# Performance work log

Measured on AMD Instinct MI355X. Metric: run time of the kernel, lower is better.

The kernel has to match this reference:

```python
import jax, jax.numpy as jnp
from jax import lax

D_MODEL = 1024
BATCH = 32
SEQ = 256
DEPTH = 2
DEC_BATCH = 8
DEC_SEQ = 1024
PAST_LEN = 256

GRID_W = 64
Q_BLOCK = 128
CHUNK = 128
HEAD_DIM = 64
ATTN_W = D_MODEL // 2
N_HEADS = ATTN_W // HEAD_DIM
N_KV_HEADS = N_HEADS // 4
KV_W = N_KV_HEADS * HEAD_DIM
LRU_W = D_MODEL // 4
LRU_BLOCKS = 4
LRU_BW = LRU_W // LRU_BLOCKS
CONV_W = 4
RG_C = 8.0
MLP_W = D_MODEL // 4
MLP_GROUPS = 4
MLP_GW = MLP_W // MLP_GROUPS
MIX_W = ATTN_W + LRU_W + MLP_W
IN_W = ATTN_W + 2 * KV_W + 2 * LRU_W + 2 * MLP_W
SPLITS = (ATTN_W, ATTN_W + KV_W, ATTN_W + 2 * KV_W,
          ATTN_W + 2 * KV_W + LRU_W, ATTN_W + 2 * KV_W + 2 * LRU_W)
D_FF = 4 * D_MODEL
ROPE_THETA = 10000.0
ALPHA = (2 * DEPTH) ** 0.25
BETA = (8 * DEPTH) ** -0.25
EPS = 1e-6


def _layernorm(x, g, b):
    xf = x.astype(jnp.float32)
    mu = jnp.mean(xf, -1, keepdims=True)
    var = jnp.mean(jnp.square(xf - mu), -1, keepdims=True)
    return ((xf - mu) * lax.rsqrt(var + EPS) * g + b).astype(x.dtype)


def _rmsnorm(x, g):
    xf = x.astype(jnp.float32)
    return (xf * lax.rsqrt(jnp.mean(xf * xf, -1, keepdims=True) + EPS) * g).astype(x.dtype)


def _axial_rope(x):
    L = x.shape[1]
    rows = L // GRID_W
    pos_row = jnp.repeat(jnp.arange(rows), GRID_W).astype(jnp.float32)
    pos_col = jnp.tile(jnp.arange(GRID_W), rows).astype(jnp.float32)
    n_f = HEAD_DIM // 4
    inv = ROPE_THETA ** (-jnp.arange(n_f, dtype=jnp.float32) / n_f)
    ang = jnp.concatenate([pos_row[:, None] * inv, pos_col[:, None] * inv], -1)
    cos = jnp.cos(ang)[None, :, None, :]
    sin = jnp.sin(ang)[None, :, None, :]
    x1 = x[..., 0::2].astype(jnp.float32)
    x2 = x[..., 1::2].astype(jnp.float32)
    o = jnp.stack([x1 * cos - x2 * sin, x1 * sin + x2 * cos], -1)
    return o.reshape(x.shape).astype(x.dtype)


def _block_attention(q, k, v):
    B, Lq = q.shape[:2]
    G = N_HEADS // N_KV_HEADS
    nb = Lq // Q_BLOCK
    qb = q.reshape(B, nb, Q_BLOCK, N_KV_HEADS, G, HEAD_DIM).transpose(1, 0, 2, 3, 4, 5)
    scale = HEAD_DIM ** -0.5

    def one_block(qblk):
        s = jnp.einsum('bqkgd,btkd->bkgqt', qblk, k).astype(jnp.float32) * scale
        p = jax.nn.softmax(s, axis=-1).astype(v.dtype)
        return jnp.einsum('bkgqt,btkd->bqkgd', p, v)

    o = lax.map(one_block, qb)
    return o.transpose(1, 0, 2, 3, 4, 5).reshape(B, Lq, ATTN_W)


def _dwconv(x, w, b):
    L = x.shape[1]
    left = (CONV_W - 1) // 2
    right = CONV_W - 1 - left
    xp = jnp.pad(x, ((0, 0), (left, right), (0, 0)))
    return sum(xp[:, j:j + L] * w[j] for j in range(CONV_W)) + b


def _rglru_dir(x, wa, ba, wx, bx, lam, h0):
    B, L, _ = x.shape
    xb = x.reshape(B, L, LRU_BLOCKS, LRU_BW)
    r = jax.nn.sigmoid((jnp.einsum('blnc,ncd->blnd', xb, wa).reshape(B, L, LRU_W) + ba).astype(jnp.float32))
    i = jax.nn.sigmoid((jnp.einsum('blnc,ncd->blnd', xb, wx).reshape(B, L, LRU_W) + bx).astype(jnp.float32))
    log_a = -RG_C * jax.nn.softplus(-lam.astype(jnp.float32)) * r
    a = jnp.exp(log_a)
    u = jnp.sqrt(-jnp.expm1(2.0 * log_a)) * i * x.astype(jnp.float32)

    def combine(e1, e2):
        a1, b1 = e1
        a2, b2 = e2
        return a1 * a2, a2 * b1 + b2

    A, Bc = lax.associative_scan(combine, (a, u), axis=1)
    h = A * h0.astype(jnp.float32)[:, None, :] + Bc
    return h, h[:, -1]


def _rglru_bidir(x, lp, h0):
    hf, sf = _rglru_dir(x, lp['wa'][0], lp['ba'][0], lp['wx'][0], lp['bx'][0], lp['lam'][0], h0[:, 0])
    hb, sb = _rglru_dir(jnp.flip(x, 1), lp['wa'][1], lp['ba'][1], lp['wx'][1], lp['bx'][1],
                        lp['lam'][1], h0[:, 1])
    y = (hf + jnp.flip(hb, 1)).astype(x.dtype)
    return y, jnp.stack([sf, sb], 1).astype(x.dtype)


def _chunk_gmlp(zm, lp):
    z = jax.nn.gelu(zm)
    u, v = z[..., :MLP_W], z[..., MLP_W:]
    v = _layernorm(v, lp['mlp_g'], lp['mlp_b'])
    B, L, _ = v.shape
    vb = v.reshape(B, L // CHUNK, CHUNK, MLP_GROUPS, MLP_GW)
    s = jnp.einsum('gpq,bnqgc->bnpgc', lp['ws'], vb) + lp['bs'].T[None, None, :, :, None]
    return u * s.reshape(B, L, MLP_W)


def _mixer(h, lp, ctx):
    B, L, _ = h.shape
    z = h @ lp['w_in']
    q, k, v, xr, gr, zm = jnp.split(z, SPLITS, axis=-1)
    q = _rmsnorm(q.reshape(B, L, N_HEADS, HEAD_DIM), lp['q_g'])
    k = _rmsnorm(k.reshape(B, L, N_KV_HEADS, HEAD_DIM), lp['k_g'])
    v = v.reshape(B, L, N_KV_HEADS, HEAD_DIM)
    if ctx is None:
        attn = _block_attention(q, k, v)
        h0 = jnp.zeros((B, 2, LRU_W), h.dtype)
    else:
        ck, cv, cs = ctx
        keys = jnp.concatenate([ck, _axial_rope(k)], axis=1)
        vals = jnp.concatenate([cv, v], axis=1)
        attn = _block_attention(_axial_rope(q), keys, vals)
        h0 = cs
    xc = _dwconv(xr, lp['conv_w'], lp['conv_b'])
    y_lru, s_fin = _rglru_bidir(xc, lp, h0)
    y_lru = y_lru * jax.nn.gelu(gr)
    y_mlp = _chunk_gmlp(zm, lp)
    out = jnp.concatenate([attn, y_lru, y_mlp], axis=-1) @ lp['w_out']
    return out, k, v, s_fin


def _layer(x, mod, lp, ctx):
    sh1, sc1, g1, sh2, sc2, g2 = jnp.split(mod, 6, axis=-1)
    out, k, v, s = _mixer(x * (1 + sc1) + sh1, lp, ctx)
    x = _layernorm(ALPHA * x + g1 * out, lp['ln1_g'], lp['ln1_b'])
    hff = x * (1 + sc2) + sh2
    f = jnp.square(jax.nn.relu(hff @ lp['w_ff1'] + lp['b_ff1'])) @ lp['w_ff2'] + lp['b_ff2']
    x = _layernorm(ALPHA * x + g2 * f, lp['ln2_g'], lp['ln2_b'])
    return x, k, v, s


def setup_inputs(seed: int = 0) -> dict:
    key = jax.random.key(seed)
    ks = jax.random.split(key, 40)
    nrm = lambda i, shape, s: jax.random.normal(ks[i], shape, jnp.float32) * s
    a8 = jax.random.uniform(ks[20], (DEPTH, 2, LRU_W), jnp.float32, 0.9, 0.999)
    sig = a8 ** (1.0 / RG_C)
    lam = jnp.log(sig) - jnp.log1p(-sig)
    return {
        "x_prompt": nrm(0, (BATCH, SEQ, D_MODEL), 1.0),
        "x_sample": nrm(1, (DEC_BATCH, DEC_SEQ, D_MODEL), 1.0),
        "c": nrm(2, (DEC_BATCH, D_MODEL), 1.0),
        "cache_k": nrm(3, (DEC_BATCH, DEPTH, PAST_LEN, N_KV_HEADS, HEAD_DIM), 1.0),
        "cache_v": nrm(4, (DEC_BATCH, DEPTH, PAST_LEN, N_KV_HEADS, HEAD_DIM), 1.0),
        "state_lru": nrm(5, (DEC_BATCH, DEPTH, 2, LRU_W), 0.5),
        "c_ctx": nrm(6, (D_MODEL,), 1.0),
        "w_ada": nrm(7, (DEPTH, D_MODEL, 6 * D_MODEL), 0.5 * D_MODEL ** -0.5),
        "b_ada": nrm(8, (DEPTH, 6 * D_MODEL), 0.02),
        "w_in": nrm(9, (DEPTH, D_MODEL, IN_W), D_MODEL ** -0.5),
        "q_norm_g": 1.0 + nrm(10, (DEPTH, HEAD_DIM), 0.02),
        "k_norm_g": 1.0 + nrm(11, (DEPTH, HEAD_DIM), 0.02),
        "conv_w": nrm(12, (DEPTH, CONV_W, LRU_W), CONV_W ** -0.5),
        "conv_b": nrm(13, (DEPTH, LRU_W), 0.02),
        "lru_wa": nrm(14, (DEPTH, 2, LRU_BLOCKS, LRU_BW, LRU_BW), LRU_BW ** -0.5),
        "lru_ba": nrm(15, (DEPTH, 2, LRU_W), 0.02),
        "lru_wx": nrm(16, (DEPTH, 2, LRU_BLOCKS, LRU_BW, LRU_BW), LRU_BW ** -0.5),
        "lru_bx": nrm(17, (DEPTH, 2, LRU_W), 0.02),
        "lru_lam": lam,
        "mlp_norm_g": 1.0 + nrm(18, (DEPTH, MLP_W), 0.02),
        "mlp_norm_b": nrm(19, (DEPTH, MLP_W), 0.02),
        "mlp_ws": nrm(21, (DEPTH, MLP_GROUPS, CHUNK, CHUNK), 0.5 * CHUNK ** -0.5),
        "mlp_bs": 1.0 + nrm(22, (DEPTH, MLP_GROUPS, CHUNK), 0.02),
        "w_out": nrm(23, (DEPTH, MIX_W, D_MODEL), BETA * MIX_W ** -0.5),
        "ln1_g": 1.0 + nrm(24, (DEPTH, D_MODEL), 0.02),
        "ln1_b": nrm(25, (DEPTH, D_MODEL), 0.02),
        "w_ff1": nrm(26, (DEPTH, D_MODEL, D_FF), D_MODEL ** -0.5),
        "b_ff1": nrm(27, (DEPTH, D_FF), 0.02),
        "w_ff2": nrm(28, (DEPTH, D_FF, D_MODEL), BETA * D_FF ** -0.5),
        "b_ff2": nrm(29, (DEPTH, D_MODEL), 0.02),
        "ln2_g": 1.0 + nrm(30, (DEPTH, D_MODEL), 0.02),
        "ln2_b": nrm(31, (DEPTH, D_MODEL), 0.02),
    }


def reference(x_prompt, x_sample, c, cache_k, cache_v, state_lru, c_ctx, w_ada, b_ada, w_in,
              q_norm_g, k_norm_g, conv_w, conv_b, lru_wa, lru_ba, lru_wx, lru_bx, lru_lam,
              mlp_norm_g, mlp_norm_b, mlp_ws, mlp_bs, w_out, ln1_g, ln1_b, w_ff1, b_ff1,
              w_ff2, b_ff2, ln2_g, ln2_b):
    y_prompt = x_prompt
    y_sample = x_sample
    new_k, new_v, new_s = [], [], []
    for l in range(DEPTH):
        lp = dict(w_in=w_in[l], q_g=q_norm_g[l], k_g=k_norm_g[l], conv_w=conv_w[l], conv_b=conv_b[l],
                  wa=lru_wa[l], ba=lru_ba[l], wx=lru_wx[l], bx=lru_bx[l], lam=lru_lam[l],
                  mlp_g=mlp_norm_g[l], mlp_b=mlp_norm_b[l], ws=mlp_ws[l], bs=mlp_bs[l],
                  w_out=w_out[l], ln1_g=ln1_g[l], ln1_b=ln1_b[l], w_ff1=w_ff1[l], b_ff1=b_ff1[l],
                  w_ff2=w_ff2[l], b_ff2=b_ff2[l], ln2_g=ln2_g[l], ln2_b=ln2_b[l])
        mod_ctx = (jax.nn.silu(c_ctx) @ w_ada[l] + b_ada[l])[None, None, :]
        mod_lat = (jax.nn.silu(c) @ w_ada[l] + b_ada[l])[:, None, :]
        y_prompt, k_l, v_l, s_l = _layer(y_prompt, mod_ctx, lp, None)
        new_k.append(k_l)
        new_v.append(v_l)
        new_s.append(s_l)
        y_sample, _, _, _ = _layer(y_sample, mod_lat, lp,
                                   (cache_k[:, l], cache_v[:, l], state_lru[:, l]))
    new_cache_k = jnp.stack(new_k, axis=1)
    new_cache_v = jnp.stack(new_v, axis=1)
    new_state_lru = jnp.stack(new_s, axis=1)
    return (y_prompt, y_sample, new_cache_k, new_cache_v, new_state_lru)
```

## Files before the change

kernel.hip:

```cpp
#include <hip/hip_runtime.h>
#include <hip/hip_cooperative_groups.h>
#include <cstdio>
#include <cstdint>
namespace cg = cooperative_groups;

#ifndef MULTI_LAUNCH
#define MULTI_LAUNCH 0
#endif

typedef unsigned short bf16_t;
using bf16x8 = __attribute__((ext_vector_type(8))) short;
using f32x4 = __attribute__((ext_vector_type(4))) float;
#define DEV __device__ __forceinline__
#define VTID ((int)(threadIdx.x & 255))
#define VBID ((int)(blockIdx.x * 2 + (threadIdx.x >> 8)))
#define VNB ((int)(gridDim.x * 2))

constexpr int MT = 16384;
constexpr int NPHASE = 18;
constexpr size_t OFF_YK = 16777216, OFF_YV = OFF_YK + 2097152, OFF_ST = OFF_YV + 2097152;
constexpr float ALPHA = 1.41421356237f;
constexpr float QSCALE = 0.125f * 1.4426950408889634f;
constexpr int SMEM_BYTES = 131072;

// ... 53 lines not shown
}
DEV void transpose_w(const float* __restrict__ W, bf16_t* __restrict__ Wt, int K, int N, int tk, int tn, char* smem) {
  transpose_tile(W + (size_t)(tk * 64) * N + tn * 64, Wt + (size_t)(tn * 64) * K + tk * 64, N, K, smem);
}

DEV void tr_desc(const Params& p, int t, const float*& src, int& lds_, bf16_t*& dst, int& ldd) {
  if (t < 2 * 2768) {
    const int l = t / 2768, r = t % 2768;
    const float* W; bf16_t* Wt; int K, N, tk, tn;
    if (r < 448) { W = p.w_in + (size_t)l * 1024 * 1792; Wt = p.wt_in + (size_t)l * 1792 * 1024; K = 1024; N = 1792; tk = r / 28; tn = r % 28; }
    else if (r < 704) { const int i = r - 448; W = p.w_out + (size_t)l * 1024 * 1024; Wt = p.wt_out + (size_t)l * 1024 * 1024; K = 1024; N = 1024; tk = i / 16; tn = i % 16; }
    else if (r < 1728) { const int i = r - 704; W = p.w_ff1 + (size_t)l * 1024 * 4096; Wt = p.wt_ff1 + (size_t)l * 4096 * 1024; K = 1024; N = 4096; tk = i / 64; tn = i % 64; }
    else if (r < 2752) { const int i = r - 1728; W = p.w_ff2 + (size_t)l * 4096 * 1024; Wt = p.wt_ff2 + (size_t)l * 1024 * 4096; K = 4096; N = 1024; tk = i / 16; tn = i % 16; }
    else {
      const int idx = r - 2752, dir = idx >> 3, blk = (idx >> 1) & 3, mat = idx & 1;
      src = (mat == 0 ? p.lru_wa : p.lru_wx) + (size_t)(((l * 2 + dir) * 4 + blk)) * 4096; lds_ = 64;
      dst = p.wt_lru + (size_t)((((l * 2 + dir) * 4 + blk) * 2 + mat)) * 4096; ldd = 64; return;
    }
    src = W + (size_t)(tk * 64) * N + tn * 64; lds_ = N; dst = Wt + (size_t)(tn * 64) * K + tk * 64; ldd = K;
  } else {
    const int j = t - 2 * 2768, tt = j & 3, kvh = (j >> 2) & 1, l = (j >> 3) & 1, b = j >> 4;
    src = p.cache_v + ((size_t)(b * 2 + l) * 256 + tt * 64) * 128 + kvh * 64; lds_ = 128;
    dst = p.vt_lat + ((size_t)((l * 8 + b) * 2 + kvh) * 64) * 1280 + tt * 64; ldd = 1280;
  }
}

DEV int tr_map(int list, int idx) {
  if (list == 0) return idx < 448 ? idx : (idx < 464 ? 2752 + (idx - 448) : (idx < 480 ? 5520 + (idx - 464) : 5536 + (idx - 480)));
  return idx < 2304 ? 448 + idx : 2768 + (idx - 2304);
}
DEV void transpose_all(const Params& p, char* smem, int list, int hb, int nhb) {
  const int NTR = list == 0 ? 608 : 5056;
  float* T = (float*)smem;
  const int tid = VTID, kr = tid >> 4, n4 = (tid & 15) * 4;
  int t = hb;
  if (t >= NTR) return;
  const float* src; bf16_t* dst; int lds_, ldd;
  tr_desc(p, tr_map(list, t), src, lds_, dst, ldd);
  float4 cur[4];
#pragma unroll
  for (int i = 0; i < 4; ++i) cur[i] = *(const float4*)(src + (size_t)(kr + 16 * i) * lds_ + n4);
  while (t < NTR) {
    const int tn = t + nhb;
    const float* nsrc = src; bf16_t* ndst = dst; int nlds = lds_, nldd = ldd;
    float4 nxt[4];
    if (tn < NTR) {
      tr_desc(p, tr_map(list, tn), nsrc, nlds, ndst, nldd);
#pragma unroll
      for (int i = 0; i < 4; ++i) nxt[i] = *(const float4*)(nsrc + (size_t)(kr + 16 * i) * nlds + n4);
    }
#pragma unroll
    for (int i = 0; i < 4; ++i) {
      const int k = kr + 16 * i;
      T[k * 65 + n4 + 0] = cur[i].x; T[k * 65 + n4 + 1] = cur[i].y; T[k * 65 + n4 + 2] = cur[i].z; T[k * 65 + n4 + 3] = cur[i].w;
    }
    __syncthreads();
#pragma unroll
    for (int i = 0; i < 2; ++i) {
      const int n = (tid >> 3) + 32 * i, k8 = (tid & 7) * 8;
      U8 o;
#pragma unroll
      for (int j = 0; j < 4; ++j) o.w[j] = pack2(T[(k8 + 2 * j) * 65 + n], T[(k8 + 2 * j + 1) * 65 + n]);
      *(uint4*)(dst + (size_t)n * ldd + k8) = o.u;
    }
    __syncthreads();
    if (tn < NTR) {
#pragma unroll
      for (int i = 0; i < 4; ++i) cur[i] = nxt[i];
    }
    src = nsrc; dst = ndst; lds_ = nlds; ldd = nldd; t = tn;
  }
}

DEV void phase0(const Params& p, char* smem) {
  const int tid = VTID;
  const int NT0 = 192 - 128, NITEMS = 192 + 64 + 2;
  for (int it = VBID; it < NITEMS; it += VNB) {
    if (it < 192) {
      const int l = it / 96, n0 = (it % 96) * 64;
      float* s = (float*)smem;
      float* red = s + 9 * 1024;
      for (int idx = tid; idx < 9 * 1024; idx += 256) {
        int c = idx >> 10, k = idx & 1023;
        float v = (c == 0) ? p.c_ctx[k] : p.c[(c - 1) * 1024 + k];
        s[idx] = v / (1.f + __expf(-v));
      }
      __syncthreads();
      const int w = tid >> 6, lane = tid & 63, cq = lane & 15, ks = lane >> 4;
      const int kbase = (w * 4 + ks) * 64;
      float acc[9][4];
#pragma unroll
      for (int c = 0; c < 9; ++c) { acc[c][0] = 0.f; acc[c][1] = 0.f; acc[c][2] = 0.f; acc[c][3] = 0.f; }
      const float* wp = p.w_ada + ((size_t)l * 1024 + kbase) * 6144 + n0 + cq * 4;
      for (int kb = 0; kb < 64; kb += 16) {
        float4 wv[16];
#pragma unroll
        for (int j = 0; j < 16; ++j) wv[j] = *(const float4*)(wp + (size_t)(kb + j) * 6144);
#pragma unroll
        for (int j = 0; j < 16; ++j)
#pragma unroll
          for (int c = 0; c < 9; ++c) {
            const float sv = s[c * 1024 + kbase + kb + j];
            acc[c][0] += sv * wv[j].x; acc[c][1] += sv * wv[j].y; acc[c][2] += sv * wv[j].z; acc[c][3] += sv * wv[j].w;
          }
      }
#pragma unroll
      for (int c = 0; c < 9; ++c)
#pragma unroll
        for (int e = 0; e < 4; ++e) {
          float a = acc[c][e];
          a += __shfl_xor(a, 16); a += __shfl_xor(a, 32);
          if (ks == 0) red[(w * 9 + c) * 64 + cq * 4 + e] = a;
        }
      __syncthreads();
      for (int idx = tid; idx < 576; idx += 256) {
        int c = idx >> 6, nn = idx & 63;
        float v = red[(0 * 9 + c) * 64 + nn] + red[(1 * 9 + c) * 64 + nn] + red[(2 * 9 + c) * 64 + nn] + red[(3 * 9 + c) * 64 + nn] +
                  p.b_ada[l * 6144 + n0 + nn];
        p.mod[((size_t)l * 9 + c) * 6144 + n0 + nn] = v;
      }
      __syncthreads();
    } else if (it >= NT0 + 128 && it < NT0 + 192) {
      const int j = it - NT0 - 128;
#pragma unroll
      for (int i = 0; i < 4; ++i) {
        const int e = (j * 1024 + i * 256 + tid) * 8;
        const int d = e & 63, kvh = (e >> 6) & 1, t = (e >> 7) & 255, l = (e >> 15) & 1, b = e >> 16;
        const float4 a0 = *(const float4*)(p.cache_k + e), a1 = *(const float4*)(p.cache_k + e + 4);
        U8 o; o.w[0] = pack2(a0.x, a0.y); o.w[1] = pack2(a0.z, a0.w); o.w[2] = pack2(a1.x, a1.y); o.w[3] = pack2(a1.z, a1.w);
        *(uint4*)(p.kb_lat + ((size_t)((l * 8 + b) * 2 + kvh) * 1280 + t) * 64 + d) = o.u;
      }
    } else if (it >= NT0 + 192) {
      if (it == NT0 + 192)
      for (int idx = tid; idx < 1024; idx += 256) {
        int pp = idx >> 4, f = idx & 15;
        float inv = powf(10000.f, -(float)f / 16.f);
        float ang = (float)pp * inv;
        float nrev = rintf(ang * 0.15915494309189535f);
        float r = fmaf(-nrev, 6.28125f, ang);
        r = fmaf(-nrev, 0.0019353071795864769f, r);
        p.rope[idx * 2 + 0] = __cosf(r);
        p.rope[idx * 2 + 1] = __sinf(r);
      }
      if (it == NT0 + 192)
      for (int idx = tid; idx < 1024; idx += 256) {
        const float xn = -p.lru_lam[idx];
        p.cdec[idx] = -8.f * (fmaxf(xn, 0.f) + log1pf(expf(-fabsf(xn))));
      }
    }
  }
  transpose_all(p, smem, 0, VBID, VNB);
}

DEV void ln_mod_phase(const Params& p, int l, int mode) {
  const int lane = threadIdx.x & 63, w = threadIdx.x >> 6;
  const float* lg = nullptr; const float* lb = nullptr;
  if (mode == 1) { lg = p.ln2_g + (l - 1) * 1024; lb = p.ln2_b + (l - 1) * 1024; }
  else if (mode == 2) { lg = p.ln1_g + l * 1024; lb = p.ln1_b + l * 1024; }
  else if (mode == 3) { lg = p.ln2_g + l * 1024; lb = p.ln2_b + l * 1024; }
  const int shoff = (mode == 2) ? 3072 : 0;
  const int mstride = gridDim.x * 8;
  float4 nv[4];
  {
    const int m = xrow(blockIdx.x * 8 + w);
    const float* src = (mode == 0) ? ((m < 8192) ? p.x_prompt + (size_t)m * 1024 : p.x_sample + (size_t)(m - 8192) * 1024) : p.out + (size_t)m * 1024;
#pragma unroll
    for (int i = 0; i < 4; ++i) nv[i] = *(const float4*)(src + i * 256 + lane * 4);
  }
  for (int vm = blockIdx.x * 8 + w; vm < MT; vm += mstride) {
    const int m = xrow(vm);
    float4 v[4];
#pragma unroll
    for (int i = 0; i < 4; ++i) v[i] = nv[i];
    {
      const int mn = xrow((vm + mstride < MT) ? vm + mstride : vm);
      const float* src = (mode == 0) ? ((mn < 8192) ? p.x_prompt + (size_t)mn * 1024 : p.x_sample + (size_t)(mn - 8192) * 1024) : p.out + (size_t)mn * 1024;
#pragma unroll
      for (int i = 0; i < 4; ++i) nv[i] = *(const float4*)(src + i * 256 + lane * 4);
    }
    if (mode != 0) {
      float s = 0.f;
#pragma unroll
      for (int i = 0; i < 4; ++i) s += v[i].x + v[i].y + v[i].z + v[i].w;
      const float mean = wave_sum(s) * (1.f / 1024.f);
      float s2 = 0.f;
#pragma unroll
      for (int i = 0; i < 4; ++i) { float a = v[i].x - mean, b = v[i].y - mean, c = v[i].z - mean, d = v[i].w - mean; s2 += a * a + b * b + c * c + d * d; }
      const float rstd = rsqrtf(wave_sum(s2) * (1.f / 1024.f) + 1e-6f);
#pragma unroll
      for (int i = 0; i < 4; ++i) {
        float4 g = *(const float4*)(lg + i * 256 + lane * 4), b = *(const float4*)(lb + i * 256 + lane * 4);
        v[i].x = (v[i].x - mean) * rstd * g.x + b.x; v[i].y = (v[i].y - mean) * rstd * g.y + b.y;
        v[i].z = (v[i].z - mean) * rstd * g.z + b.z; v[i].w = (v[i].w - mean) * rstd * g.w + b.w;
        if (mode == 3) *(float4*)(p.out + (size_t)m * 1024 + i * 256 + lane * 4) = v[i];
      }
      if (mode != 3 && lane == 0) *(float2*)(p.rstat + (size_t)m * 2) = make_float2(mean, rstd);
    }
    if (mode != 3) {
      const float* md = p.mod + ((size_t)l * 9 + cond_of(m)) * 6144 + shoff;
#pragma unroll
      for (int i = 0; i < 4; ++i) {
        float4 sh = *(const float4*)(md + i * 256 + lane * 4), sc = *(const float4*)(md + 1024 + i * 256 + lane * 4);
        uint2 o;
        o.x = pack2(v[i].x * (1.f + sc.x) + sh.x, v[i].y * (1.f + sc.y) + sh.y);
        o.y = pack2(v[i].z * (1.f + sc.z) + sh.z, v[i].w * (1.f + sc.w) + sh.w);
        *(uint2*)(p.abuf + (size_t)m * 1024 + i * 256 + lane * 4) = o;
      }
    }
  }
}

#define LAS3 __attribute__((address_space(3)))
namespace g8 {
constexpr int BM = 256, BK = 64, HALF = 128, HTB = HALF * BK * 2, NXCD = 8, WGM = 4;
DEV int lds_byte(int r, int c) { const int st = (r >> 4) * 2 + (c >> 5), rr = r & 15, cc = c & 31, ob = rr * 64 + cc * 2; return st * 1024 + (ob ^ (((ob >> 9) & 1) << 5)); }
DEV void stage_rc(int b, int& R, int& C) { const int st = b / 1024, sb = b % 1024, swz = sb ^ (((sb >> 9) & 1) << 5); R = (st >> 1) * 16 + swz / 64; C = (st & 1) * 32 + (swz % 64) / 2; }
DEV bool unit_of(int i, int nM, int nN, int& pm, int& pn) {
  const int nwg = nM * nN;
  const long L = (long)i * gridDim.x + blockIdx.x; if (L >= nwg) return false;
  int wgid = (int)L; { const int q = nwg / NXCD, r = nwg % NXCD, xcd = wgid % NXCD, off = wgid / NXCD; wgid = (xcd < r ? xcd * (q + 1) : r * (q + 1) + (xcd - r) * q) + off; }
  const int nig = WGM * nN, gid = wgid / nig, fm = gid * WGM, gsz = (nM - fm) < WGM ? (nM - fm) : WGM;
  pm = own_panel(fm + ((wgid % nig) % gsz)); pn = (wgid % nig) / gsz; return true;
}
}

template <int EPI>
DEV void gemm_epilogue(const Params& p, int l, f32x4 (&acc)[2][2][4][2], int pm, int pn, int wr, int wc, int fr, int fq) {
  const int brow = pm * 256, bcol = pn * 256;
  const float* md = p.mod + ((size_t)l * 9 + cond_of(brow)) * 6144;
#pragma unroll
  for (int bj = 0; bj < 2; ++bj)
#pragma unroll
    for (int n = 0; n < 2; ++n) {
      const int col = bcol + bj * 128 + wc * 32 + n * 16 + fq * 4;
      float4 gate = make_float4(0.f, 0.f, 0.f, 0.f), bias = make_float4(0.f, 0.f, 0.f, 0.f);
      if (EPI == 2) gate = *(const float4*)(md + 2048 + col);
      if (EPI == 3) bias = *(const float4*)(p.b_ff1 + l * 4096 + col);
      if (EPI == 4) { gate = *(const float4*)(md + 5120 + col); bias = *(const float4*)(p.b_ff2 + l * 1024 + col); }
#pragma unroll
      for (int ai = 0; ai < 2; ++ai)
#pragma unroll
        for (int m = 0; m < 4; ++m) {
          const int row = brow + ai * 128 + wr * 64 + m * 16 + fr;
          const f32x4 v = acc[ai][bj][m][n];
          if (EPI == 1) {
            uint2 o; o.x = pack2(v[0], v[1]); o.y = pack2(v[2], v[3]);
            *(uint2*)(p.zf + (size_t)row * 1792 + col) = o;
          } else if (EPI == 2) {
            const float* xs = (l == 0) ? ((row < 8192) ? p.x_prompt + (size_t)row * 1024 : p.x_sample + (size_t)(row - 8192) * 1024) : p.out + (size_t)row * 1024;
            const float4 x = *(const float4*)(xs + col);
            *(float4*)(p.out + (size_t)row * 1024 + col) = make_float4(ALPHA * x.x + gate.x * v[0], ALPHA * x.y + gate.y * v[1], ALPHA * x.z + gate.z * v[2], ALPHA * x.w + gate.w * v[3]);
          } else if (EPI == 3) {
            const float t0 = fmaxf(v[0] + bias.x, 0.f), t1 = fmaxf(v[1] + bias.y, 0.f), t2 = fmaxf(v[2] + bias.z, 0.f), t3 = fmaxf(v[3] + bias.w, 0.f);
            uint2 o; o.x = pack2(t0 * t0, t1 * t1); o.y = pack2(t2 * t2, t3 * t3);
            *(uint2*)(p.zf + (size_t)row * 4096 + col) = o;
          } else {
            float* xo = p.out + (size_t)row * 1024 + col;
            const float4 x = *(const float4*)xo;
            *(float4*)xo = make_float4(ALPHA * x.x + gate.x * (v[0] + bias.x), ALPHA * x.y + gate.y * (v[1] + bias.y), ALPHA * x.z + gate.z * (v[2] + bias.z), ALPHA * x.w + gate.w * (v[3] + bias.w));
          }
        }
    }
}

template <int EPI>
DEV void gemm_epilogue_lnres(const Params& p, int l, f32x4 (&acc)[2][2][4][2], int pm, int pn, int wr, int wc, int fr, int fq) {
  const int brow = pm * 256, bcol = pn * 256;
  const float* md = p.mod + ((size_t)l * 9 + cond_of(brow)) * 6144;
  float mean[2][4], rstd[2][4];
  {
    const unsigned so = (unsigned)(brow + wr * 64 + fr) * 2u;
#pragma unroll
    for (int ai = 0; ai < 2; ++ai)
#pragma unroll
      for (int m = 0; m < 4; ++m) { const float2 t = *(const float2*)(p.rstat + (so + (unsigned)((ai * 128 + m * 16) * 2))); mean[ai][m] = t.x; rstd[ai][m] = t.y; }
  }
  const float* lg = (EPI == 2) ? p.ln2_g + (l - 1) * 1024 : p.ln1_g + l * 1024;
  const float* lb = (EPI == 2) ? p.ln2_b + (l - 1) * 1024 : p.ln1_b + l * 1024;
  const unsigned co = (unsigned)(bcol + wc * 32 + fq * 4);
  const unsigned ro = (unsigned)(brow + wr * 64 + fr) * 1024u + co;
#pragma unroll
  for (int bj = 0; bj < 2; ++bj)
#pragma unroll
    for (int n = 0; n < 2; ++n) {
      unsigned col = co + (unsigned)(bj * 128 + n * 16), rb = ro + (unsigned)(bj * 128 + n * 16);
      asm volatile("" : "+v"(col), "+v"(rb));
      float4 gate, bias = make_float4(0.f, 0.f, 0.f, 0.f);
      if (EPI == 2) gate = *(const float4*)(md + 2048 + col);
      else { gate = *(const float4*)(md + 5120 + col); bias = *(const float4*)(p.b_ff2 + l * 1024 + col); }
      const float4 g4 = *(const float4*)(lg + col), b4 = *(const float4*)(lb + col);
#pragma unroll
      for (int ai = 0; ai < 2; ++ai)
#pragma unroll
        for (int m = 0; m < 4; ++m) {
          float* xo = p.out + (rb + (unsigned)((ai * 128 + m * 16) * 1024));
          const float4 x = *(const float4*)xo;
          const float mu = mean[ai][m], rr = rstd[ai][m];
          const f32x4 v = acc[ai][bj][m][n];
          const float x0 = (x.x - mu) * rr * g4.x + b4.x, x1 = (x.y - mu) * rr * g4.y + b4.y, x2 = (x.z - mu) * rr * g4.z + b4.z, x3 = (x.w - mu) * rr * g4.w + b4.w;
          *(float4*)xo = make_float4(ALPHA * x0 + gate.x * (v[0] + bias.x), ALPHA * x1 + gate.y * (v[1] + bias.y), ALPHA * x2 + gate.z * (v[2] + bias.z), ALPHA * x3 + gate.w * (v[3] + bias.w));
        }
    }
}

template <int EPI>
DEV void gemm_phase(const Params& p, int l, const bf16_t* Ag, const bf16_t* Btg, int N, int K, LAS3 unsigned char* lds) {
  using namespace g8;
  const int tid = threadIdx.x, wid = __builtin_amdgcn_readfirstlane(tid >> 6), lane = tid & 63, wr = wid >> 2, wc = wid & 3, fr = lane & 15, fq = lane >> 4;
  const int nt = K / BK, nM = MT / BM, nN = N / BM;
  unsigned voff[2];
#pragma unroll
  for (int i = 0; i < 2; ++i) { int R, C; stage_rc(tid * 16 + i * 8192, R, C); voff[i] = (unsigned)(R * K + C) * 2u; }
  const size_t kstep = (size_t)(BK * 2);
  const size_t hstep = (size_t)HALF * K * 2;
  const size_t tstep = 2 * hstep;
  const unsigned ldsw = (unsigned)wid * 1024u;
  const int aoff = lds_byte(wr * 64 + fr, fq * 8), boff = lds_byte(wc * 32 + fr, fq * 8);
#define PG8_SA(b, h) (((b) * 2 + (h)) * HTB)
#define PG8_SB(b, h) ((4 + (b) * 2 + (h)) * HTB)
#define PG8_STAGE(bufoff, gbase) do { _Pragma("unroll") for (int _i = 0; _i < 2; ++_i) \
    __builtin_amdgcn_global_load_lds((const unsigned*)((const char*)(gbase) + voff[_i]), (LAS3 unsigned*)(lds + (bufoff) + ldsw + _i * 8192), 16, 0, 0); } while (0)
#define PG8_LDA(dst, b, h) do { _Pragma("unroll") for (int m = 0; m < 4; ++m) _Pragma("unroll") for (int k = 0; k < 2; ++k) dst[m][k] = *(const LAS3 bf16x8*)(lds + PG8_SA(b, h) + aoff + m * 2048 + k * 1024); } while (0)
#define PG8_LDB(dst, b, h) do { _Pragma("unroll") for (int n = 0; n < 2; ++n) _Pragma("unroll") for (int k = 0; k < 2; ++k) dst[n][k] = *(const LAS3 bf16x8*)(lds + PG8_SB(b, h) + boff + n * 2048 + k * 1024); } while (0)
#define PG8_MMA(ai, bj, At_, Bt_) do { __builtin_amdgcn_s_setprio(1); _Pragma("unroll") for (int m = 0; m < 4; ++m) _Pragma("unroll") for (int n = 0; n < 2; ++n) _Pragma("unroll") for (int k = 0; k < 2; ++k) \
    acc[ai][bj][m][n] = __builtin_amdgcn_mfma_f32_16x16x32_bf16(Bt_[n][k], At_[m][k], acc[ai][bj][m][n], 0, 0, 0); __builtin_amdgcn_s_setprio(0); } while (0)
#define PG8_WAIT_V(n) asm volatile("s_waitcnt vmcnt(" #n ")" ::: "memory")
#define PG8_WAIT_L(n) asm volatile("s_waitcnt lgkmcnt(" #n ")" ::: "memory")
#define PG8_BAR __builtin_amdgcn_s_barrier()
// ... 505 lines not shown
    float pc[15], hl[15];
#pragma unroll
    for (int i = 0; i < 15; ++i) {
      const bool act = i < k;
      const size_t e = (size_t)(ms + 64 * i + 63) * 256 + C;
      pc[i] = act ? PCf[e] : 1.f; hl[i] = act ? HLf[e] : 0.f;
    }
#pragma unroll
    for (int i = 0; i < 15; ++i) cf = pc[i] * cf + hl[i];
  }
  {
    float pc[15], hl[15];
#pragma unroll
    for (int i = 0; i < 15; ++i) {
      const int tix = nt - 1 - i;
      const bool act = tix > k;
      const size_t e = (size_t)(ms + 64 * tix) * 256 + C;
      pc[i] = act ? PCb[e] : 1.f; hl[i] = act ? HLb[e] : 0.f;
    }
#pragma unroll
    for (int i = 0; i < 15; ++i) cb = pc[i] * cb + hl[i];
  }
  float hf_last = 0.f, hb_first = 0.f;
#pragma unroll 16
  for (int t = th; t < th + 32; ++t) {
    const size_t m = m0 + t;
    const float hf = PCf[m * 256 + C] * cf + HLf[m * 256 + C];
    const float hb = PCb[m * 256 + C] * cb + HLb[m * 256 + C];
    const float g = gelu_t(bf2f(p.zf[m * 1792 + 1024 + C]));
    p.abuf[m * 1024 + 512 + C] = f2bf((hf + hb) * g);
    if (t == 0) hb_first = hb;
    if (t == 63) hf_last = hf;
  }
  if (!lat) {
    if (k == nt - 1 && th == 32) p.out[OFF_ST + ((size_t)(b * 2 + l) * 2 + 0) * 256 + C] = hf_last;
    if (k == 0 && th == 0) p.out[OFF_ST + ((size_t)(b * 2 + l) * 2 + 1) * 256 + C] = hb_first;
  }
}

DEV void mixer_phase(const Params& p, int l, char* smem_raw, char* smem) {
  {
    const int x = blockIdx.x & 7, j = blockIdx.x >> 3;
#pragma unroll 1
    for (int k = 0; k < 4; ++k) attn_item(p, l, ((k >> 1) << 9) + 64 * x + j + 32 * (k & 1), smem_raw);
  }
  {
    const int x = blockIdx.x & 7, lh = (blockIdx.x >> 3) * 2 + (threadIdx.x >> 8);
    lru_apply_item(p, l, (own_row(x, (lh >> 1) * 64) >> 6) * 2 + (lh & 1));
    gmlp_item(p, l, (own_row(x, (lh >> 2) * 128) >> 7) * 4 + (lh & 3), smem);
  }
}

DEV void prep_phase_full(const Params& p, int l, char* smem) {
  {
    const int xcd = blockIdx.x & 7, lh = (blockIdx.x >> 3) * 2 + (threadIdx.x >> 8);
#pragma unroll 1
    for (int k = 0; k < 2; ++k) { const int li = lh + 64 * k; lru_gate_item(p, l, (own_row(xcd, (li >> 2) * 64) >> 6) * 4 + (li & 3), smem); }
  }
  const int lane = threadIdx.x & 63, mstride = gridDim.x * 8;
  int vm = blockIdx.x * 8 + (threadIdx.x >> 6);
  const int coff = lane < 32 ? 512 + lane * 8 : 1536 + (lane - 32) * 8;
  uint4 n1 = *(const uint4*)(p.zf + (size_t)xrow(vm) * 1792 + coff);
  uint4 n2 = *(const uint4*)(p.zf + (size_t)xrow((vm + mstride < MT) ? vm + mstride : vm) * 1792 + coff);
  for (; vm < MT; vm += mstride) {
    const uint4 c = n1; n1 = n2;
    const int mn = xrow((vm + 2 * mstride < MT) ? vm + 2 * mstride : vm);
    n2 = *(const uint4*)(p.zf + (size_t)mn * 1792 + coff);
    prep_token_row(p, l, xrow(vm), lane, c);
  }
}


#define XB_TMO      128
#define XB_XCNT(j)  (256  + 64 * (j))
#define XB_XSUB(j)  (1280 + 64 * (j))
#define XB_XGEN(j)  (2304 + 64 * (j))
#define XB_TOP      3328
#define XB_TOPGEN   3392
#define XCD_BAR_WORDS 3456
#define XB_SPIN_CAP (1u << 18)
#define LAS __attribute__((address_space(3)))
DEV unsigned xb_ld(unsigned* p) { return __hip_atomic_load(p, __ATOMIC_RELAXED, __HIP_MEMORY_SCOPE_AGENT); }
DEV unsigned xb_add(unsigned* p, unsigned v) { return __hip_atomic_fetch_add(p, v, __ATOMIC_RELAXED, __HIP_MEMORY_SCOPE_AGENT); }
DEV unsigned xb_xcc_id() { return (unsigned)__builtin_amdgcn_s_getreg((3 << 11) | 20) & 0xFu; }
#define XB_SPIN(cond, bar) do { unsigned _sp = 0; while (cond) { __builtin_amdgcn_s_sleep(1); \
    if ((++_sp & 255u) == 0u) { if (xb_ld(&(bar)[XB_TMO])) break; if (_sp > XB_SPIN_CAP) { atomicAdd(&(bar)[XB_TMO], 1u); break; } } } } while (0)
struct XcdBarrier { unsigned* bar; unsigned x; volatile LAS unsigned* st; };
DEV XcdBarrier xcd_barrier_post(unsigned* bar, volatile LAS unsigned* st) {
  XcdBarrier b; b.bar = bar; b.x = xb_xcc_id(); b.st = st;
  if (threadIdx.x == 0) (void)xb_add(&bar[XB_XCNT(b.x)], 1u);
  return b;
}
DEV void xcd_barrier_complete(unsigned* bar, unsigned x, unsigned& nloc, unsigned& nx) {
  const unsigned G = gridDim.x * gridDim.y * gridDim.z;
  unsigned sum, cnt, mine, sp = 0u;
  for (;;) {
    sum = 0u; cnt = 0u; mine = 0u;
#pragma unroll
    for (unsigned j = 0; j < 16; ++j) { const unsigned c = xb_ld(&bar[XB_XCNT(j)]); sum += c; cnt += (c > 0u) ? 1u : 0u; mine = (j == x) ? c : mine; }
    if (sum == G) break;
    __builtin_amdgcn_s_sleep(1);
    if ((++sp & 255u) == 0u) { if (xb_ld(&bar[XB_TMO])) break; if (sp > XB_SPIN_CAP) { atomicAdd(&bar[XB_TMO], 1u); break; } }
  }
  nloc = mine > 0u ? mine : 1u; nx = cnt > 0u ? cnt : 1u;
}
DEV void xcd_barrier(const XcdBarrier& b) {
  asm volatile("s_waitcnt vmcnt(0)" ::: "memory");
  __syncthreads();
  if (threadIdx.x == 0) {
    unsigned* bar = b.bar;
    __builtin_amdgcn_s_waitcnt(0);
    unsigned nloc = b.st[0], nx = b.st[1];
    if (nloc == 0u) { xcd_barrier_complete(bar, b.x, nloc, nx); b.st[0] = nloc; b.st[1] = nx; }
    const unsigned old = xb_add(&bar[XB_XSUB(b.x)], 1u);
    const unsigned gen = old / nloc;
    if (old + 1u == (gen + 1u) * nloc) {
      __builtin_amdgcn_fence(__ATOMIC_RELEASE, "agent");
      asm volatile("s_waitcnt vmcnt(0)" ::: "memory");
      const unsigned og = xb_add(&bar[XB_TOP], 1u);
      const unsigned tg = og / nx;
      if (og + 1u == (tg + 1u) * nx) xb_add(&bar[XB_TOPGEN], 1u);
      else XB_SPIN(xb_ld(&bar[XB_TOPGEN]) == tg, bar);
      __builtin_amdgcn_fence(__ATOMIC_ACQUIRE, "agent");
      xb_add(&bar[XB_XGEN(b.x)], 1u);
      asm volatile("s_waitcnt vmcnt(0)" ::: "memory");
    } else {
      XB_SPIN(xb_ld(&bar[XB_XGEN(b.x)]) == gen, bar);
      __builtin_amdgcn_fence(__ATOMIC_ACQUIRE, "agent");
      asm volatile("s_waitcnt vmcnt(0)" ::: "memory");
    }
  }
  __syncthreads();
}

#define XB_MISMATCH 160
#define XB_WREADY 192
DEV void xcd_barrier_local(const XcdBarrier& b) {
  asm volatile("s_waitcnt vmcnt(0)" ::: "memory");
  __syncthreads();
  if (threadIdx.x == 0) {
    unsigned* bar = b.bar;
    __builtin_amdgcn_s_waitcnt(0);
    const unsigned nloc = b.st[0];
    const unsigned old = xb_add(&bar[XB_XSUB(b.x)], 1u);
    const unsigned gen = old / nloc;
    if (old + 1u == (gen + 1u) * nloc) xb_add(&bar[XB_XGEN(b.x)], 1u);
    else XB_SPIN(xb_ld(&bar[XB_XGEN(b.x)]) == gen, bar);
    __builtin_amdgcn_fence(__ATOMIC_ACQUIRE, "agent");
    asm volatile("s_waitcnt vmcnt(0)" ::: "memory");
  }
  __syncthreads();
}

#define PH(i, call) if (ph_lo <= (i) && (i) < ph_hi) { if ((i) > ph_lo) { if ((i) >= 2 && xcd_local) xcd_barrier_local(xb); else xcd_barrier(xb); } call; }
#define LAYER_REST(l, b) \
  PH(b + 1, gemm_phase<1>(p, l, p.abuf, p.wt_in + (size_t)l * 1792 * 1024, 1792, 1024, (LAS3 unsigned char*)smem_raw)) \
  PH(b + 2, prep_phase_full(p, l, smem)) \
  PH(b + 3, mixer_phase(p, l, smem_raw, smem)) \
  PH(b + 4, if (l == 0 && xcd_local) { if (threadIdx.x == 0) { XB_SPIN(xb_ld(&p.bar[XB_WREADY]) < 128u, p.bar); __builtin_amdgcn_fence(__ATOMIC_ACQUIRE, "agent"); asm volatile("s_waitcnt vmcnt(0)" ::: "memory"); } __syncthreads(); } \
            gemm_phase<2>(p, l, p.abuf, p.wt_out + (size_t)l * 1024 * 1024, 1024, 1024, (LAS3 unsigned char*)smem_raw)) \
  PH(b + 5, ln_mod_phase(p, l, 2)) \
  PH(b + 6, gemm_phase<3>(p, l, p.abuf, p.wt_ff1 + (size_t)l * 4096 * 1024, 4096, 1024, (LAS3 unsigned char*)smem_raw)) \
  PH(b + 7, gemm_phase<4>(p, l, p.zf, p.wt_ff2 + (size_t)l * 1024 * 4096, 1024, 4096, (LAS3 unsigned char*)smem_raw))

__global__ void __launch_bounds__(512, 2) mega_kernel(Params p, int ph_lo, int ph_hi) {
  extern __shared__ __attribute__((aligned(16))) char smem_raw[];
  char* smem = smem_raw + (threadIdx.x >> 8) * 65536;
  __shared__ uint4 xb_words;
  if (threadIdx.x == 0) xb_words = make_uint4(0u, 0u, 0u, 0u);
  __syncthreads();
  XcdBarrier xb = xcd_barrier_post(p.bar, (volatile LAS unsigned*)&xb_words);
  if (threadIdx.x == 0) atomicOr(&p.bar[XB_MISMATCH + (blockIdx.x & 7u)], 1u << xb.x);
  if (ph_hi > 1000) { cg::grid_group grid = cg::this_grid(); grid.sync(); }
  bool xcd_local = false;
  PH(0, phase0(p, smem))
  PH(1, { unsigned all = 0u; bool one = true;
          for (int c = 0; c < 8; ++c) { const unsigned m = xb_ld(&p.bar[XB_MISMATCH + c]); one = one && (__builtin_popcount(m) == 1); all |= m; }
          xcd_local = one && all == 0xFFu && gridDim.x == 256; }
        if (xcd_local) {
          if (blockIdx.x & 4u) {
            transpose_all(p, smem, 1, ((int)(blockIdx.x & 3u) + 4 * (int)(blockIdx.x >> 3)) * 2 + (int)(threadIdx.x >> 8), 256);
            asm volatile("s_waitcnt vmcnt(0)" ::: "memory");
            __syncthreads();
            if (threadIdx.x == 0) { __builtin_amdgcn_fence(__ATOMIC_RELEASE, "agent"); asm volatile("s_waitcnt vmcnt(0)" ::: "memory"); xb_add(&p.bar[XB_WREADY], 1u); }
          }
        } else { transpose_all(p, smem, 1, VBID, VNB); xcd_barrier(xb); }
        ln_mod_phase(p, 0, 0))
#undef LAYER0_P1
  LAYER_REST(0, 1)
  PH(9, ln_mod_phase(p, 1, 1))
  LAYER_REST(1, 9)
  PH(17, ln_mod_phase(p, 1, 3))
}

extern "C" void kernel_launch(void* const* d_in, const int* in_sizes, int n_in, void* d_out, int out_size, void* d_ws, size_t ws_size,
                              hipStream_t stream) {
  static int grid_blocks = 0;
  if (!grid_blocks) {
    int dev = 0, cus = 0, per_cu = 0;
    hipGetDevice(&dev);
    hipDeviceGetAttribute(&cus, hipDeviceAttributeMultiprocessorCount, dev);
    hipFuncSetAttribute((const void*)mega_kernel, hipFuncAttributeMaxDynamicSharedMemorySize, SMEM_BYTES);
    hipOccupancyMaxActiveBlocksPerMultiprocessor(&per_cu, (const void*)mega_kernel, 512, SMEM_BYTES);
    if (per_cu < 1) per_cu = 1;
    if (per_cu > 1) per_cu = 1;
    grid_blocks = cus * per_cu;
  }
  Params p{};
  const float** pin = (const float**)&p;
  for (int i = 0; i < 32; ++i) pin[i] = (const float*)d_in[i];
  p.out = (float*)d_out;
  char* ws = (char*)d_ws;
  size_t off = 0;
  p.bar = (unsigned*)(ws + off); off += 16384;
  p.rstat = (float*)(ws + off); off += (size_t)MT * 2 * 4;
  p.kb_lat = (bf16_t*)(ws + off); off += (size_t)2 * 8 * 2 * 1280 * 64 * 2;
  p.vt_lat = (bf16_t*)(ws + off); off += (size_t)2 * 8 * 2 * 1280 * 64 * 2;
  p.kb_ctx = (bf16_t*)(ws + off); off += (size_t)32 * 2 * 256 * 64 * 2;
  p.vt_ctx = (bf16_t*)(ws + off); off += (size_t)32 * 2 * 256 * 64 * 2;
  p.wt_in = (bf16_t*)(ws + off); off += (size_t)2 * 1792 * 1024 * 2;
  p.wt_out = (bf16_t*)(ws + off); off += (size_t)2 * 1024 * 1024 * 2;
  p.wt_ff1 = (bf16_t*)(ws + off); off += (size_t)2 * 4096 * 1024 * 2;
  p.wt_ff2 = (bf16_t*)(ws + off); off += (size_t)2 * 4096 * 1024 * 2;
  p.wt_lru = (bf16_t*)(ws + off); off += (size_t)64 * 4096 * 2;
  p.mod = (float*)(ws + off); off += (size_t)2 * 9 * 6144 * 4;
  p.rope = (float*)(ws + off); off += (size_t)2048 * 4;
  p.cdec = (float*)(ws + off); off += (size_t)1024 * 4;
  p.abuf = (bf16_t*)(ws + off); off += (size_t)MT * 1024 * 2;
  p.zf = (bf16_t*)(ws + off);
  p.au = (float*)(ws + off + (size_t)MT * 1792 * 2);
  off += (size_t)MT * 4096 * 2;
  if (off > ws_size) { fprintf(stderr, "workspace too small: need %zu have %zu\n", off, ws_size); return; }
  (void)hipMemsetAsync(p.bar, 0, XCD_BAR_WORDS * 4, stream);
#if MULTI_LAUNCH
  for (int ph = 0; ph < NPHASE; ++ph) {
    hipLaunchKernelGGL(mega_kernel, dim3(grid_blocks), dim3(512), SMEM_BYTES, stream, p, ph, ph + 1);
  }
#else
  int lo = 0, hi = NPHASE;
  void* args[] = {&p, &lo, &hi};
  hipError_t e = hipLaunchCooperativeKernel((void*)mega_kernel, dim3(grid_blocks), dim3(512), args, SMEM_BYTES, stream);
  if (e != hipSuccess) fprintf(stderr, "cooperative launch failed: %s (grid %d)\n", hipGetErrorString(e), grid_blocks);
#endif
}
```

Before: 1.267 ms.

## Fuse LayerNorm phases into GEMM teams with per-row-panel team barriers

When the XCD-local path is active, the post-GEMM LayerNorm phases (after w_out and after ff2) no longer get their own grid-wide phase. Instead, the blocks that produced a 256-row panel wait on a per-panel team counter and then normalise those rows themselves. This removes several full-grid barriers per layer and gives better cache locality, in exchange for extra atomic counters and a larger barrier memset. Correctness depends on the team mapping covering all rows and on the round counters being right.

```diff
diff --git a/kernel.hip b/kernel.hip
--- a/kernel.hip
+++ b/kernel.hip
@@ -229,7 +229,7 @@
   transpose_all(p, smem, 0, VBID, VNB);
 }
 
-DEV void ln_mod_phase(const Params& p, int l, int mode) {
+DEV void ln_mod_phase(const Params& p, int l, int mode, int team_base = -1) {
   const int lane = threadIdx.x & 63, w = threadIdx.x >> 6;
   const float* lg = nullptr; const float* lb = nullptr;
   if (mode == 1) { lg = p.ln2_g + (l - 1) * 1024; lb = p.ln2_b + (l - 1) * 1024; }
@@ -238,19 +238,20 @@
   const int shoff = (mode == 2) ? 3072 : 0;
   const int mstride = gridDim.x * 8;
   float4 nv[4];
+#define LNM_ROW(vm_) (team_base >= 0 ? team_base + w + 8 * ((vm_) >> 11) : xrow(vm_))
   {
-    const int m = xrow(blockIdx.x * 8 + w);
+    const int m = LNM_ROW(blockIdx.x * 8 + w);
     const float* src = (mode == 0) ? ((m < 8192) ? p.x_prompt + (size_t)m * 1024 : p.x_sample + (size_t)(m - 8192) * 1024) : p.out + (size_t)m * 1024;
 #pragma unroll
     for (int i = 0; i < 4; ++i) nv[i] = *(const float4*)(src + i * 256 + lane * 4);
   }
   for (int vm = blockIdx.x * 8 + w; vm < MT; vm += mstride) {
-    const int m = xrow(vm);
+    const int m = LNM_ROW(vm);
     float4 v[4];
 #pragma unroll
     for (int i = 0; i < 4; ++i) v[i] = nv[i];
     {
-      const int mn = xrow((vm + mstride < MT) ? vm + mstride : vm);
+      const int mn = LNM_ROW((vm + mstride < MT) ? vm + mstride : vm);
       const float* src = (mode == 0) ? ((mn < 8192) ? p.x_prompt + (size_t)mn * 1024 : p.x_sample + (size_t)(mn - 8192) * 1024) : p.out + (size_t)mn * 1024;
 #pragma unroll
       for (int i = 0; i < 4; ++i) nv[i] = *(const float4*)(src + i * 256 + lane * 4);
@@ -1062,16 +1063,38 @@
   __syncthreads();
 }
 
+#define XB_TEAM(pm) (3520 + 8 * (pm))
+DEV void team_barrier(unsigned* bar, int pm, unsigned target) {
+  asm volatile("s_waitcnt vmcnt(0)" ::: "memory");
+  __syncthreads();
+  if (threadIdx.x == 0) {
+    __builtin_amdgcn_s_waitcnt(0);
+    xb_add(&bar[XB_TEAM(pm)], 1u);
+    XB_SPIN(xb_ld(&bar[XB_TEAM(pm)]) < target, bar);
+    __builtin_amdgcn_fence(__ATOMIC_ACQUIRE, "agent");
+    asm volatile("s_waitcnt vmcnt(0)" ::: "memory");
+  }
+  __syncthreads();
+}
+DEV void team_ln(const Params& p, int l, int mode, unsigned round) {
+  int pm, pn;
+  if (!g8::unit_of(0, MT / 256, 4, pm, pn)) return;
+  team_barrier(p.bar, pm, 4u * round);
+  ln_mod_phase(p, l, mode, pm * 256 + pn * 64);
+}
+
 #define PH(i, call) if (ph_lo <= (i) && (i) < ph_hi) { if ((i) > ph_lo) { if ((i) >= 2 && xcd_local) xcd_barrier_local(xb); else xcd_barrier(xb); } call; }
 #define LAYER_REST(l, b) \
   PH(b + 1, gemm_phase<1>(p, l, p.abuf, p.wt_in + (size_t)l * 1792 * 1024, 1792, 1024, (LAS3 unsigned char*)smem_raw)) \
   PH(b + 2, prep_phase_full(p, l, smem)) \
   PH(b + 3, mixer_phase(p, l, smem_raw, smem)) \
   PH(b + 4, if (l == 0 && xcd_local) { if (threadIdx.x == 0) { XB_SPIN(xb_ld(&p.bar[XB_WREADY]) < 128u, p.bar); __builtin_amdgcn_fence(__ATOMIC_ACQUIRE, "agent"); asm volatile("s_waitcnt vmcnt(0)" ::: "memory"); } __syncthreads(); } \
-            gemm_phase<2>(p, l, p.abuf, p.wt_out + (size_t)l * 1024 * 1024, 1024, 1024, (LAS3 unsigned char*)smem_raw)) \
-  PH(b + 5, ln_mod_phase(p, l, 2)) \
+            gemm_phase<2>(p, l, p.abuf, p.wt_out + (size_t)l * 1024 * 1024, 1024, 1024, (LAS3 unsigned char*)smem_raw); \
+            if (xcd_local) team_ln(p, l, 2, 2u * l + 1u)) \
+  if (!xcd_local) { PH(b + 5, ln_mod_phase(p, l, 2)) } \
   PH(b + 6, gemm_phase<3>(p, l, p.abuf, p.wt_ff1 + (size_t)l * 4096 * 1024, 4096, 1024, (LAS3 unsigned char*)smem_raw)) \
-  PH(b + 7, gemm_phase<4>(p, l, p.zf, p.wt_ff2 + (size_t)l * 1024 * 4096, 1024, 4096, (LAS3 unsigned char*)smem_raw))
+  PH(b + 7, gemm_phase<4>(p, l, p.zf, p.wt_ff2 + (size_t)l * 1024 * 4096, 1024, 4096, (LAS3 unsigned char*)smem_raw); \
+            if (xcd_local) team_ln(p, l == 0 ? 1 : 1, l == 0 ? 1 : 3, 2u * l + 2u))
 
 __global__ void __launch_bounds__(512, 2) mega_kernel(Params p, int ph_lo, int ph_hi) {
   extern __shared__ __attribute__((aligned(16))) char smem_raw[];
@@ -1098,9 +1121,9 @@
         ln_mod_phase(p, 0, 0))
 #undef LAYER0_P1
   LAYER_REST(0, 1)
-  PH(9, ln_mod_phase(p, 1, 1))
+  if (!xcd_local) { PH(9, ln_mod_phase(p, 1, 1)) }
   LAYER_REST(1, 9)
-  PH(17, ln_mod_phase(p, 1, 3))
+  if (!xcd_local) { PH(17, ln_mod_phase(p, 1, 3)) }
 }
 
 extern "C" void kernel_launch(void* const* d_in, const int* in_sizes, int n_in, void* d_out, int out_size, void* d_ws, size_t ws_size,
@@ -1141,7 +1164,7 @@
   p.au = (float*)(ws + off + (size_t)MT * 1792 * 2);
   off += (size_t)MT * 4096 * 2;
   if (off > ws_size) { fprintf(stderr, "workspace too small: need %zu have %zu\n", off, ws_size); return; }
-  (void)hipMemsetAsync(p.bar, 0, XCD_BAR_WORDS * 4, stream);
+  (void)hipMemsetAsync(p.bar, 0, 16384, stream);
 #if MULTI_LAUNCH
   for (int ph = 0; ph < NPHASE; ++ph) {
     hipLaunchKernelGGL(mega_kernel, dim3(grid_blocks), dim3(512), SMEM_BYTES, stream, p, ph, ph + 1);
```

After: 1.256 ms. About the same (-0.9%).
